# Optimization experiments

Hardware: AMD Instinct MI355X
Metric: run time of the kernel (lower is better)

Reference implementation:

```python
"""Hybrid decoder layer (Hymba-style parallel head groups) with two causal token mixers.

Each layer is a single mixer sub-layer with sandwich RMSNorm and adaLN conditioning:
  shift, scale, gate = split(W_ada silu(c) + b_ada)
  h   = RMSNorm_pre(x) * (1 + scale) + shift
  P   = h @ W_in   (one combined projection, columns partitioned among head groups)
  gMLP groups  : u * (tril(W_s) LN(v) + b) within 128-position chunks, times silu(gate_g)
  retention    : multi-scale decayed retention (chunkwise recurrent), GroupNorm, times silu(gate_r)
  y   = RMSNorm_post(concat(gmlp, retention) @ W_out)
  x  <- x + gate * y

Inputs : x (BATCH, SEQ, D_MODEL) f32, c (BATCH, D_MODEL) f32, positions (BATCH, SEQ) int32,
         per-layer parameters stacked along a leading DEPTH axis.
Output : (BATCH, SEQ, D_MODEL).
"""
import jax, jax.numpy as jnp
from jax import lax
import numpy as np

D_MODEL = 1024
BATCH = 16
SEQ = 2048
DEPTH = 1

CHUNK = 128
MIX_WIDTH = D_MODEL
GMLP_WIDTH = MIX_WIDTH // 2
GMLP_GROUP_DIM = 128
N_GMLP_GROUPS = GMLP_WIDTH // GMLP_GROUP_DIM
RET_WIDTH = MIX_WIDTH - GMLP_WIDTH
RET_HEAD_DIM = 128
N_RET_HEADS = RET_WIDTH // RET_HEAD_DIM
ROPE_THETA = 10000.0
EPS = 1e-6
PROJ_SIZES = [GMLP_WIDTH, GMLP_WIDTH, GMLP_WIDTH, RET_WIDTH, RET_WIDTH, RET_WIDTH, RET_WIDTH]
PROJ_WIDTH = sum(PROJ_SIZES)
PROJ_SPLITS = [int(i) for i in np.cumsum(PROJ_SIZES)[:-1]]


def rmsnorm(x, g):
    xf = x.astype(jnp.float32)
    y = xf * lax.rsqrt(jnp.mean(xf * xf, axis=-1, keepdims=True) + EPS)
    return (y * g.astype(jnp.float32)).astype(x.dtype)


def group_layernorm(x, g):
    xf = x.astype(jnp.float32)
    mu = jnp.mean(xf, axis=-1, keepdims=True)
    var = jnp.mean(jnp.square(xf - mu), axis=-1, keepdims=True)
    return ((xf - mu) * lax.rsqrt(var + EPS) * g.astype(jnp.float32)).astype(x.dtype)


def rotary(x, positions):
    half = x.shape[-1] // 2
    inv_freq = 1.0 / (ROPE_THETA ** (jnp.arange(half, dtype=jnp.float32) / half))
    ang = positions.astype(jnp.float32)[..., None] * inv_freq
    cos = jnp.cos(ang)[:, :, None, :].astype(x.dtype)
    sin = jnp.sin(ang)[:, :, None, :].astype(x.dtype)
    x1, x2 = x[..., :half], x[..., half:]
    return jnp.concatenate([x1 * cos - x2 * sin, x2 * cos + x1 * sin], axis=-1)


def gmlp_branch(u, v, gate, ln_g, w_s, b_s):
    B, S, _ = u.shape
    nc = S // CHUNK
    v = v.reshape(B, nc, CHUNK, N_GMLP_GROUPS, GMLP_GROUP_DIM)
    v = group_layernorm(v, ln_g.reshape(N_GMLP_GROUPS, GMLP_GROUP_DIM))
    causal = jnp.tril(jnp.ones((CHUNK, CHUNK), dtype=w_s.dtype))
    ws = w_s * causal[None]
    mixed = jnp.einsum('gts,bnsgd->bntgd', ws, v) + b_s.T[None, None, :, :, None]
    out = u.reshape(B, nc, CHUNK, N_GMLP_GROUPS, GMLP_GROUP_DIM) * mixed
    return out.reshape(B, S, GMLP_WIDTH) * jax.nn.silu(gate)


def retention_branch(q, k, v, gate, positions, gn_g):
    B, S, _ = q.shape
    nc = S // CHUNK
    H, Dh = N_RET_HEADS, RET_HEAD_DIM
    q = rotary(q.reshape(B, S, H, Dh), positions)
    k = rotary(k.reshape(B, S, H, Dh), positions) * (Dh ** -0.5)
    v = v.reshape(B, S, H, Dh)
    q = q.reshape(B, nc, CHUNK, H, Dh)
    k = k.reshape(B, nc, CHUNK, H, Dh)
    v = v.reshape(B, nc, CHUNK, H, Dh)

    log_gamma = jnp.log(1.0 - 2.0 ** (-5.0 - jnp.arange(H, dtype=jnp.float32)))
    idx = jnp.arange(CHUNK, dtype=jnp.float32)
    diff = idx[:, None] - idx[None, :]
    decay_mask = jnp.where(diff[None] >= 0,
                           jnp.exp(jnp.maximum(diff, 0.0)[None] * log_gamma[:, None, None]),
                           0.0)

    scores = jnp.einsum('bnqhd,bnkhd->bnhqk', q, k) * decay_mask[None, None]
    intra = jnp.einsum('bnhqk,bnkhe->bnqhe', scores, v)

    k_decay = jnp.exp((CHUNK - 1.0 - idx)[:, None] * log_gamma[None, :])
    kv_chunk = jnp.einsum('bnkhd,bnkhe,kh->bnhde', k, v, k_decay)
    chunk_decay = jnp.exp(CHUNK * log_gamma)[None, :, None, None]

    def step(state, kv):
        return state * chunk_decay + kv, state

    init = jnp.zeros_like(kv_chunk[:, 0])
    _, states = lax.scan(step, init, jnp.moveaxis(kv_chunk, 1, 0))
    states = jnp.moveaxis(states, 0, 1)

    q_decay = jnp.exp((idx + 1.0)[:, None] * log_gamma[None, :])
    cross = jnp.einsum('bnqhd,bnhde,qh->bnqhe', q, states, q_decay)

    o = (intra + cross).reshape(B, S, H, Dh)
    o = group_layernorm(o, gn_g.reshape(H, Dh)).astype(gate.dtype)
    return o.reshape(B, S, RET_WIDTH) * jax.nn.silu(gate)


def hybrid_layer(x, c, positions, w_ada, b_ada, g_pre, w_in, gmlp_ln_g, gmlp_ws, gmlp_bs,
                 ret_gn_g, w_out, g_post):
    mod = jnp.einsum('bd,de->be', jax.nn.silu(c), w_ada) + b_ada
    shift, scale, gate = jnp.split(mod, 3, axis=-1)
    h = rmsnorm(x, g_pre) * (1.0 + scale[:, None, :]) + shift[:, None, :]
    proj = jnp.einsum('bsd,de->bse', h, w_in)
    gu, gv, gg, rq, rk, rv, rg = jnp.split(proj, PROJ_SPLITS, axis=-1)
    y_gmlp = gmlp_branch(gu, gv, gg, gmlp_ln_g, gmlp_ws, gmlp_bs)
    y_ret = retention_branch(rq, rk, rv, rg, positions, ret_gn_g)
    y = jnp.concatenate([y_gmlp, y_ret], axis=-1)
    y = rmsnorm(jnp.einsum('bsm,md->bsd', y, w_out), g_post)
    return x + gate[:, None, :] * y


def setup_inputs(seed: int = 0) -> dict:
    key = jax.random.key(seed)
    ks = jax.random.split(key, 14)
    f32 = jnp.float32
    x = jax.random.normal(ks[0], (BATCH, SEQ, D_MODEL), f32)
    c = jax.random.normal(ks[1], (BATCH, D_MODEL), f32)
    positions = jnp.broadcast_to(jnp.arange(SEQ, dtype=jnp.int32)[None, :], (BATCH, SEQ))
    w_ada = jax.random.normal(ks[2], (DEPTH, D_MODEL, 3 * D_MODEL), f32) * (0.5 * D_MODEL ** -0.5)
    b_ada = jax.random.normal(ks[3], (DEPTH, 3 * D_MODEL), f32) * 0.02
    g_pre = 1.0 + 0.02 * jax.random.normal(ks[4], (DEPTH, D_MODEL), f32)
    w_in = jax.random.normal(ks[5], (DEPTH, D_MODEL, PROJ_WIDTH), f32) * (D_MODEL ** -0.5)
    gmlp_ln_g = 1.0 + 0.02 * jax.random.normal(ks[6], (DEPTH, GMLP_WIDTH), f32)
    gmlp_ws = jax.random.normal(ks[7], (DEPTH, N_GMLP_GROUPS, CHUNK, CHUNK), f32) * (CHUNK ** -0.5)
    gmlp_bs = 1.0 + 0.02 * jax.random.normal(ks[8], (DEPTH, N_GMLP_GROUPS, CHUNK), f32)
    ret_gn_g = 1.0 + 0.02 * jax.random.normal(ks[9], (DEPTH, RET_WIDTH), f32)
    w_out = jax.random.normal(ks[10], (DEPTH, MIX_WIDTH, D_MODEL), f32) * (MIX_WIDTH ** -0.5)
    g_post = 1.0 + 0.02 * jax.random.normal(ks[11], (DEPTH, D_MODEL), f32)
    return {"x": x, "c": c, "positions": positions, "w_ada": w_ada, "b_ada": b_ada,
            "g_pre": g_pre, "w_in": w_in, "gmlp_ln_g": gmlp_ln_g, "gmlp_ws": gmlp_ws,
            "gmlp_bs": gmlp_bs, "ret_gn_g": ret_gn_g, "w_out": w_out, "g_post": g_post}


def reference(x, c, positions, w_ada, b_ada, g_pre, w_in, gmlp_ln_g, gmlp_ws, gmlp_bs,
              ret_gn_g, w_out, g_post):
    for layer in range(DEPTH):
        x = hybrid_layer(x, c, positions, w_ada[layer], b_ada[layer], g_pre[layer], w_in[layer],
                         gmlp_ln_g[layer], gmlp_ws[layer], gmlp_bs[layer], ret_gn_g[layer],
                         w_out[layer], g_post[layer])
    return x
```

## Files before the change

kernel.hip:

```cpp
#include <hip/hip_runtime.h>
#include <stdint.h>
#include <stdio.h>

typedef __attribute__((ext_vector_type(8))) short bf16x8;
typedef __attribute__((ext_vector_type(4))) float f32x4;
typedef unsigned short u16;
#define DEVFN __device__ __forceinline__
#define NTHREADS 512
#define LAS __attribute__((address_space(3)))

#define OFF_BAR    0ull
#define OFF_MOD    16384ull
#define OFF_WINF   262144ull
#define OFF_WOUTF  7602176ull
#define OFF_WS     9699328ull
#define OFF_H      16777216ull
#define OFF_Y      83886080ull
#define OFF_QD     150994944ull
#define OFF_SG     184549376ull
#define OFF_INTRA  218103808ull
#define OFF_KV     285212672ull
#define OFF_ST     OFF_KV
#define OFF_TAB    385875968ull
#define OFF_Z      (OFF_H + 33554432ull)

#define SM_SMALL   139264
#define SM_BARW    147456
#define SM_TOTAL   (147456 + 16)

struct P {
    const float* x; const float* c; const int* pos; const float* w_ada; const float* b_ada; const float* g_pre;
    const float* w_in; const float* ln_g; const float* gws; const float* gbs; const float* gn_g; const float* w_out;
    const float* g_post; float* out; char* ws;
    int ph_lo, ph_hi;
};

typedef __attribute__((ext_vector_type(2))) __bf16 bf2_t;
DEVFN u16 f2bf(float f) { return __builtin_bit_cast(u16, (__bf16)f); }
DEVFN float bf2f(u16 h) { return __uint_as_float(((uint32_t)h) << 16); }
DEVFN uint32_t pack2(float a, float b) { bf2_t v = {(__bf16)a, (__bf16)b}; return __builtin_bit_cast(uint32_t, v); }
DEVFN void lds_barrier() { asm volatile("s_waitcnt lgkmcnt(0)\n\ts_barrier" ::: "memory"); }
DEVFN uint2 pack4(float a, float b, float c, float d) { uint2 r; r.x = pack2(a, b); r.y = pack2(c, d); return r; }
DEVFN float silu(float x) { return x * __builtin_amdgcn_rcpf(1.0f + __expf(-x)); }
template <int CTRL> DEVFN float dppf(float v) { return __int_as_float(__builtin_amdgcn_update_dpp(0, __float_as_int(v), CTRL, 0xF, 0xF, true)); }
DEVFN float red16(float v) { v += dppf<0x128>(v); v += dppf<0x124>(v); v += dppf<0x4E>(v); v += dppf<0xB1>(v); return v; }
DEVFN float red4(float v) { v += dppf<0x4E>(v); v += dppf<0xB1>(v); return v; }
DEVFN float swap1(float v) { return __int_as_float(__builtin_amdgcn_update_dpp(0, __float_as_int(v), 0xB1, 0xF, 0xF, true)); }
DEVFN uint32_t pair_pack(float a, float b, int odd) {
    const float recv = swap1(odd ? a : b);
    return odd ? pack2(recv, b) : pack2(a, recv);
}
DEVFN int swz(int row, int chunk) { return row * 256 + ((chunk ^ (row & 15)) << 4); }
DEVFN bf16x8 frag(const char* base, int tile, int ks, int fr, int fq) {
    return *(const bf16x8*)(base + swz(tile * 16 + fr, ks * 4 + fq));
}
DEVFN f32x4 mfma16(bf16x8 a, bf16x8 b, f32x4 c) { return __builtin_amdgcn_mfma_f32_16x16x32_bf16(a, b, c, 0, 0, 0); }

#define XB_TMO      128
#define XB_XCNT(j)  (256  + 64 * (j))
#define XB_XSUB(j)  (1280 + 64 * (j))
#define XB_XGEN(j)  (2304 + 64 * (j))
#define XB_TOP      3328
#define XB_TOPGEN   3392
#define XCD_BAR_WORDS 3456
#define XB_SPIN_CAP (1u << 22)
DEVFN unsigned xb_ld(unsigned* p) { return __hip_atomic_load(p, __ATOMIC_RELAXED, __HIP_MEMORY_SCOPE_AGENT); }
DEVFN unsigned xb_add(unsigned* p, unsigned v) { return __hip_atomic_fetch_add(p, v, __ATOMIC_RELAXED, __HIP_MEMORY_SCOPE_AGENT); }
DEVFN unsigned xb_xcc_id() { return (unsigned)__builtin_amdgcn_s_getreg((3 << 11) | 20) & 0xFu; }
#define XB_SPIN(cond, bar) do { unsigned _sp = 0; while (cond) { __builtin_amdgcn_s_sleep(1); \
    if ((++_sp & 255u) == 0u) { if (xb_ld(&(bar)[XB_TMO])) break; if (_sp > XB_SPIN_CAP) { atomicAdd(&(bar)[XB_TMO], 1u); break; } } } } while (0)
struct XcdBarrier { unsigned* bar; unsigned x; volatile LAS unsigned* st; };
DEVFN XcdBarrier xcd_barrier_post(unsigned* bar, volatile LAS unsigned* st) {
    XcdBarrier b; b.bar = bar; b.x = xb_xcc_id(); b.st = st;
    if (threadIdx.x == 0) (void)xb_add(&bar[XB_XCNT(b.x)], 1u);
    return b;
}
DEVFN void xcd_barrier_complete(unsigned* bar, unsigned x, unsigned& nloc, unsigned& nx) {
    const unsigned G = gridDim.x * gridDim.y * gridDim.z;
    unsigned sum, cnt, mine, sp = 0u;
    for (;;) {
        sum = 0u; cnt = 0u; mine = 0u;
#pragma unroll
        for (unsigned j = 0; j < 16; ++j) { const unsigned c = xb_ld(&bar[XB_XCNT(j)]); sum += c; cnt += (c > 0u) ? 1u : 0u; mine = (j == x) ? c : mine; }
        if (sum == G) break;
        __builtin_amdgcn_s_sleep(1);
        if ((++sp & 255u) == 0u) { if (xb_ld(&bar[XB_TMO])) break; if (sp > XB_SPIN_CAP) { atomicAdd(&bar[XB_TMO], 1u); break; } }
    }
    nloc = mine > 0u ? mine : 1u; nx = cnt > 0u ? cnt : 1u;
}
DEVFN void xcd_barrier(const XcdBarrier& b) {
    asm volatile("s_waitcnt vmcnt(0)" ::: "memory");
    __syncthreads();
    if (threadIdx.x == 0) {
        unsigned* bar = b.bar;
        __builtin_amdgcn_s_waitcnt(0);
        unsigned nloc = b.st[0], nx = b.st[1];
        if (nloc == 0u) { xcd_barrier_complete(bar, b.x, nloc, nx); b.st[0] = nloc; b.st[1] = nx; }
        const unsigned old = xb_add(&bar[XB_XSUB(b.x)], 1u);
        const unsigned gen = old / nloc;
        if (old + 1u == (gen + 1u) * nloc) {
            __builtin_amdgcn_fence(__ATOMIC_RELEASE, "agent");
            asm volatile("s_waitcnt vmcnt(0)" ::: "memory");
            const unsigned og = xb_add(&bar[XB_TOP], 1u);
            const unsigned tg = og / nx;
            if (og + 1u == (tg + 1u) * nx) xb_add(&bar[XB_TOPGEN], 1u);
            else XB_SPIN(xb_ld(&bar[XB_TOPGEN]) == tg, bar);
            __builtin_amdgcn_fence(__ATOMIC_ACQUIRE, "agent");
            xb_add(&bar[XB_XGEN(b.x)], 1u);
            asm volatile("s_waitcnt vmcnt(0)" ::: "memory");
        } else {
            XB_SPIN(xb_ld(&bar[XB_XGEN(b.x)]) == gen, bar);
            __builtin_amdgcn_fence(__ATOMIC_ACQUIRE, "agent");
            asm volatile("s_waitcnt vmcnt(0)" ::: "memory");
        }
    }
    __syncthreads();
}

DEVFN int proj_feature(int j, int w, int nt, int c) {
    if (j < 4) return nt * 512 + j * 128 + w * 16 + c;
    const int hh = j - 4;
    if (nt < 2) return (c < 8 ? 1536 : 2048) + hh * 128 + nt * 64 + w * 8 + (c & 7);
    if (nt == 2) return 2560 + hh * 128 + w * 16 + c;
    return 3072 + hh * 128 + w * 16 + c;
}

DEVFN void phase0(const P& p, char* smem, int bid, int nb) {
    const int tid = threadIdx.x, lane = tid & 63, w = __builtin_amdgcn_readfirstlane(tid >> 6);
    const int N_MOD = 768, N_WIN = 896, N_WOUT = 256, N_WS = 16;
    const int NITEMS = N_MOD + N_WIN + N_WOUT + N_WS;
    for (int it = bid; it < NITEMS; it += nb) {
        if (it < N_MOD) {
            float* sc = (float*)smem;
            float* red = (float*)(smem + 65536);
            const int cg = it >> 3, ksp = it & 7, e0 = cg * 32, d0 = ksp * 128;
            lds_barrier();
            for (int i = tid; i < 2048; i += NTHREADS) sc[i] = silu(p.c[(i >> 7) * 1024 + d0 + (i & 127)]);
            lds_barrier();
            const int col = tid & 31, kg = tid >> 5;
            float wv[8];
#pragma unroll
            for (int q = 0; q < 8; ++q) wv[q] = p.w_ada[(size_t)(d0 + kg * 8 + q) * 3072 + e0 + col];
            float acc[16];
#pragma unroll
            for (int b = 0; b < 16; ++b) {
                float a = 0.f;
#pragma unroll
                for (int q = 0; q < 8; ++q) a += sc[b * 128 + kg * 8 + q] * wv[q];
                acc[b] = a;
            }
#pragma unroll
            for (int b = 0; b < 16; ++b) red[(kg * 16 + b) * 32 + col] = acc[b];
            lds_barrier();
            {
                const int b = tid >> 5;
                float s = (ksp == 0) ? p.b_ada[e0 + col] : 0.f;
#pragma unroll
                for (int k = 0; k < 16; ++k) s += red[(k * 16 + b) * 32 + col];
                atomicAdd((float*)(p.ws + OFF_MOD) + b * 3072 + e0 + col, s);
            }
        } else if (it < N_MOD + N_WIN) {
            const int F = (it - N_MOD) * 8 + w;
            int j, ww, ks, nt;
            if (F < 3072) { j = F / 768; int rem = F % 768; ww = rem / 96; int r2 = rem % 96; ks = r2 / 3; nt = r2 % 3; }
            else { int f2 = F - 3072; j = 4 + f2 / 1024; int rem = f2 % 1024; ww = rem / 128; int r2 = rem % 128; ks = r2 / 4; nt = r2 % 4; }
            const int f = proj_feature(j, ww, nt, lane & 15);
            const int k0 = ks * 32 + (lane >> 4) * 8;
            float v[8];
#pragma unroll
            for (int q = 0; q < 8; ++q) v[q] = p.w_in[(size_t)(k0 + q) * 3584 + f];
            uint4 o; o.x = pack2(v[0], v[1]); o.y = pack2(v[2], v[3]); o.z = pack2(v[4], v[5]); o.w = pack2(v[6], v[7]);
            ((uint4*)(p.ws + OFF_WINF))[(size_t)F * 64 + lane] = o;
        } else if (it < N_MOD + N_WIN + N_WOUT) {
            const int F = (it - N_MOD - N_WIN) * 8 + w;
            const int nt = F & 3, ks = (F >> 2) & 31, hw = F >> 7;
            const int n = hw * 64 + nt * 16 + (lane & 15);
            const int k0 = ks * 32 + (lane >> 4) * 8;
            float v[8];
#pragma unroll
            for (int q = 0; q < 8; ++q) v[q] = p.w_out[(size_t)(k0 + q) * 1024 + n];
            uint4 o; o.x = pack2(v[0], v[1]); o.y = pack2(v[2], v[3]); o.z = pack2(v[4], v[5]); o.w = pack2(v[6], v[7]);
            ((uint4*)(p.ws + OFF_WOUTF))[(size_t)F * 64 + lane] = o;
        } else {
            const int base = (it - N_MOD - N_WIN - N_WOUT) * 4096 + tid * 8;
            const int t = (base >> 7) & 127, s0 = base & 127;
            float v[8];
#pragma unroll
            for (int q = 0; q < 8; ++q) v[q] = (s0 + q <= t) ? p.gws[base + q] : 0.f;
            uint4 o; o.x = pack2(v[0], v[1]); o.y = pack2(v[2], v[3]); o.z = pack2(v[4], v[5]); o.w = pack2(v[6], v[7]);
            *(uint4*)((u16*)(p.ws + OFF_WS) + base) = o;
        }
    }
}

DEVFN void phase1(const P& p, int bid, int nb) {
    const int tid = threadIdx.x, lane = tid & 63, w = __builtin_amdgcn_readfirstlane(tid >> 6);
    const float* mod = (const float*)(p.ws + OFF_MOD);
    u16* H = (u16*)(p.ws + OFF_H);
    for (int rg = bid * 8 + w; rg < 2048; rg += nb * 8) {
        const int b = rg >> 7;

        float gs[16], sh[16];
#pragma unroll
        for (int i = 0; i < 4; ++i) {
            const int col = (i * 64 + lane) * 4;
            const float4 g = *(const float4*)(p.g_pre + col);
            const float4 s = *(const float4*)(mod + b * 3072 + 1024 + col);
            const float4 t = *(const float4*)(mod + b * 3072 + col);
            gs[i * 4 + 0] = g.x * (1.f + s.x); gs[i * 4 + 1] = g.y * (1.f + s.y); gs[i * 4 + 2] = g.z * (1.f + s.z); gs[i * 4 + 3] = g.w * (1.f + s.w);
            sh[i * 4 + 0] = t.x; sh[i * 4 + 1] = t.y; sh[i * 4 + 2] = t.z; sh[i * 4 + 3] = t.w;
        }
#pragma unroll 4
        for (int r = 0; r < 16; ++r) {
            const size_t row = (size_t)rg * 16 + r;
            const float4* xr = (const float4*)(p.x + row * 1024);
            float4 v[4];
#pragma unroll
            for (int i = 0; i < 4; ++i) v[i] = xr[i * 64 + lane];
            float ss = 0.f;
#pragma unroll
            for (int i = 0; i < 4; ++i) ss += v[i].x * v[i].x + v[i].y * v[i].y + v[i].z * v[i].z + v[i].w * v[i].w;
            ss = red16(ss); ss += __shfl_xor(ss, 16); ss += __shfl_xor(ss, 32);
            const float rs = rsqrtf(ss * (1.0f / 1024.0f) + 1e-6f);
#pragma unroll
            for (int i = 0; i < 4; ++i) {
                const uint2 o = pack4(v[i].x * rs * gs[i * 4 + 0] + sh[i * 4 + 0], v[i].y * rs * gs[i * 4 + 1] + sh[i * 4 + 1],
                                      v[i].z * rs * gs[i * 4 + 2] + sh[i * 4 + 2], v[i].w * rs * gs[i * 4 + 3] + sh[i * 4 + 3]);
                *(uint2*)(H + row * 1024 + (i * 64 + lane) * 4) = o;
            }
        }
    }
}

template <int NT>
DEVFN void gemm_step(const char* An, const char* Bn, const unsigned avo, const unsigned bvo, char* smem, const int cur, const int aw,
                     const int foff0, const int foff1, f32x4 (&acc)[8][NT], const bf16x8 (&bc)[2][NT], bf16x8 (&bn)[2][NT],
                     const uint4& w0, const uint4& w1, uint4& l0, uint4& l1) {
    {
        bf16x8 x0 = *(const bf16x8*)(smem + cur + foff0), x1 = *(const bf16x8*)(smem + cur + 2048 + foff0);
#pragma unroll
        for (int g = 0; g < 8; ++g) {
            const int ss = g >> 2, m0 = (g & 3) * 2;
            bf16x8 y0 = x0, y1 = x1;
            if (g < 7) {
                const int gn = g + 1, fo = (gn >> 2) ? foff1 : foff0, mn = (gn & 3) * 2;
                y0 = *(const bf16x8*)(smem + cur + mn * 2048 + fo);
                y1 = *(const bf16x8*)(smem + cur + (mn + 1) * 2048 + fo);
            }
            if (g == 0) l0 = *(const uint4*)(An + avo);
            if (g == 1) l1 = *(const uint4*)(An + (avo + 131072u));
            if (g < 2 * NT) bn[g / NT][g % NT] = *(const bf16x8*)(Bn + (bvo + (unsigned)(g * 1024)));
            __builtin_amdgcn_sched_barrier(0);
#pragma unroll
            for (int nt = 0; nt < NT; ++nt) {
                acc[m0][nt] = mfma16(x0, bc[ss][nt], acc[m0][nt]);
                acc[m0 + 1][nt] = mfma16(x1, bc[ss][nt], acc[m0 + 1][nt]);
            }
            x0 = y0; x1 = y1;
        }
    }
    __builtin_amdgcn_sched_barrier(0);
    *(uint4*)(smem + (cur ^ 16384) + aw) = w0;
    *(uint4*)(smem + (cur ^ 16384) + aw + 8192) = w1;
    lds_barrier();
}

template <int NT, bool PF = false>
DEVFN void gemm_core(const u16* __restrict__ A, const bf16x8* __restrict__ Bf, char* smem, f32x4 (&acc)[8][NT], const char* pf = nullptr) {
    int tid_ = threadIdx.x; asm volatile("" : "+v"(tid_));
    const int tid = tid_ & 511, lane = tid & 63;
    const int fr = lane & 15, fq = lane >> 4;
    const int ar = tid >> 3, ac = tid & 7;
    const char* Ab = (const char*)A;
    const char* Bb = (const char*)Bf;
    const unsigned avo = (unsigned)(ar * 2048 + ac * 16);
    const unsigned bvo = (unsigned)(lane * 16);
    const int aw = ar * 128 + ((ac ^ (ar & 7)) << 4);
    const int foff0 = fr * 128 + (((0 + fq) ^ (fr & 7)) << 4);
    const int foff1 = fr * 128 + (((4 + fq) ^ (fr & 7)) << 4);
#pragma unroll
    for (int mt = 0; mt < 8; ++mt)
#pragma unroll
        for (int nt = 0; nt < NT; ++nt) acc[mt][nt] = (f32x4){0.f, 0.f, 0.f, 0.f};
    uint4 ra0, ra1, rb0, rb1;
    {
        const uint4 a0 = *(const uint4*)(Ab + avo), a1 = *(const uint4*)(Ab + (avo + 131072u));
        rb0 = *(const uint4*)(Ab + 128 + avo); rb1 = *(const uint4*)(Ab + 128 + (avo + 131072u));
        *(uint4*)(smem + aw) = a0;
        *(uint4*)(smem + aw + 8192) = a1;
    }
    bf16x8 b0[2][NT], b1[2][NT];
#pragma unroll
    for (int ss = 0; ss < 2; ++ss)
#pragma unroll
        for (int nt = 0; nt < NT; ++nt) b0[ss][nt] = *(const bf16x8*)(Bb + (bvo + (unsigned)((ss * NT + nt) * 1024)));
    lds_barrier();
    const unsigned pfo = (unsigned)(((tid >> 6) * 64 + lane) * 64);
    float pfv = 0.f;
#pragma unroll 1
    for (int k2 = 0; k2 < 8; ++k2) {
        if (PF) {
            asm volatile("" :: "v"(pfv));
            const float t0 = *(const float*)(pf + (pfo + (unsigned)(k2 * 65536)));
            const float t1 = *(const float*)(pf + (pfo + (unsigned)(k2 * 65536 + 32768)));
            pfv = t0 + t1;
        }
        const int n1 = 2 * k2 + 1;
        const int n2 = k2 < 7 ? 2 * k2 + 2 : 15;
        const int n3 = k2 < 7 ? 2 * k2 + 3 : 15;
        gemm_step<NT>(Ab + n2 * 128, Bb + n1 * (2 * NT * 1024), avo, bvo, smem, 0, aw, foff0, foff1, acc, b0, b1, rb0, rb1, ra0, ra1);
        gemm_step<NT>(Ab + n3 * 128, Bb + n2 * (2 * NT * 1024), avo, bvo, smem, 16384, aw, foff0, foff1, acc, b1, b0, ra0, ra1, rb0, rb1);
    }
    if (PF) asm volatile("" :: "v"(pfv));
}

#define G_VS   0
#define G_VLT  69632
#define G_WS   102400
#define G_Y    0
DEVFN void item_gmlp(const P& p, char* smem, int chunk, int g) {
    int tid_ = threadIdx.x; asm volatile("" : "+v"(tid_)); const int tid = tid_ & 511, lane = tid & 63, w = __builtin_amdgcn_readfirstlane(tid >> 6), fr = lane & 15, fq = lane >> 4;
    float* stats = (float*)(smem + SM_SMALL);
    float* bsv = (float*)(smem + SM_SMALL + 1024);
    if (tid < 128) bsv[tid] = p.gbs[g * 128 + tid];
    f32x4 acc[8][3];
    const u16* A = (const u16*)(p.ws + OFF_H) + (size_t)chunk * 128 * 1024;
    const bf16x8* Bf = (const bf16x8*)(p.ws + OFF_WINF) + ((size_t)g * 768 + w * 96) * 64;
    gemm_core<3>(A, Bf, smem, acc);
    const int d = w * 16 + fr;
    {
        float* VS = (float*)(smem + G_VS);
#pragma unroll
        for (int mt = 0; mt < 8; ++mt)
#pragma unroll
            for (int r = 0; r < 4; ++r) VS[(mt * 16 + fq * 4 + r) * 132 + d] = acc[mt][1][r];
        const uint4* wsg = (const uint4*)((const u16*)(p.ws + OFF_WS) + g * 16384);
#pragma unroll
        for (int i = 0; i < 4; ++i) {
            const int row = (tid >> 4) + 32 * i, ch = tid & 15;
            *(uint4*)(smem + G_WS + swz(row, ch)) = wsg[row * 16 + ch];
        }
    }
    lds_barrier();
    {
        const float* VS = (const float*)(smem + G_VS);
        const int row = tid >> 2, q = tid & 3;
        float v[32];
#pragma unroll
        for (int i = 0; i < 8; ++i) {
            const float4 t4 = *(const float4*)(VS + row * 132 + q * 32 + i * 4);
            v[i * 4 + 0] = t4.x; v[i * 4 + 1] = t4.y; v[i * 4 + 2] = t4.z; v[i * 4 + 3] = t4.w;
        }
        float s = 0.f;
#pragma unroll
        for (int i = 0; i < 32; ++i) s += v[i];
        s = red4(s);
        const float mean = s * (1.0f / 128.0f);
        float q2 = 0.f;
#pragma unroll
        for (int i = 0; i < 32; ++i) { const float dv = v[i] - mean; q2 += dv * dv; }
        q2 = red4(q2);
        if (q == 0) { stats[row * 2] = mean; stats[row * 2 + 1] = rsqrtf(q2 * (1.0f / 128.0f) + 1e-6f); }
    }
    lds_barrier();
    {
        const float lg = p.ln_g[g * 128 + d];
#pragma unroll
        for (int mt = 0; mt < 8; ++mt) {
            const int s0 = mt * 16 + fq * 4;
            float o[4];
#pragma unroll
            for (int r = 0; r < 4; ++r) {
                const float2 st = *(const float2*)(stats + (s0 + r) * 2);
                o[r] = (acc[mt][1][r] - st.x) * st.y * lg;
            }
            *(uint2*)(smem + G_VLT + swz(d, s0 >> 3) + (s0 & 7) * 2) = pack4(o[0], o[1], o[2], o[3]);
        }
    }
    lds_barrier();
    {
        bf16x8 bv[4];
#pragma unroll
        for (int ks = 0; ks < 4; ++ks) bv[ks] = frag(smem + G_VLT, w, ks, fr, fq);
#pragma unroll
        for (int mt = 0; mt < 8; ++mt) {
            f32x4 m = (f32x4){0.f, 0.f, 0.f, 0.f};
#pragma unroll
            for (int ks = 0; ks < 4; ++ks)
                if (ks * 32 <= mt * 16 + 15) m = mfma16(frag(smem + G_WS, mt, ks, fr, fq), bv[ks], m);
#pragma unroll
            for (int r = 0; r < 4; ++r) {
                const int t = mt * 16 + fq * 4 + r;
                const float o = acc[mt][0][r] * (m[r] + bsv[t]) * silu(acc[mt][2][r]);
                *(u16*)(smem + G_Y + t * 272 + d * 2) = f2bf(o);
            }
        }
    }
    lds_barrier();
    {
        u16* Y = (u16*)(p.ws + OFF_Y) + (size_t)chunk * 128 * 1024 + g * 128;
#pragma unroll
        for (int i = 0; i < 4; ++i) {
            const int row = (tid >> 4) + 32 * i, ch = tid & 15;
            *(uint4*)(Y + (size_t)row * 1024 + ch * 8) = *(const uint4*)(smem + G_Y + row * 272 + ch * 16);
        }
    }
    lds_barrier();
}

#define R_Q   0
#define R_K   32768
#define R_KT  65536
#define R_VT  98304
DEVFN void item_ret(const P& p, char* smem, int chunk, int hh) {
    int tid_ = threadIdx.x; asm volatile("" : "+v"(tid_)); const int tid = tid_ & 511, lane = tid & 63, w = __builtin_amdgcn_readfirstlane(tid >> 6), fr = lane & 15, fq = lane >> 4;
    float* posf = (float*)(smem + SM_SMALL);
    float* kdec = posf + 128;
    float* qdec = posf + 256;
    const float lg = __logf(1.0f - exp2f(-5.0f - (float)hh));
    if (tid < 128) {
        posf[tid] = (float)p.pos[chunk * 128 + tid];
        kdec[tid] = expf((float)(127 - tid) * lg);
        qdec[tid] = expf((float)(tid + 1) * lg);
    }
    f32x4 acc[8][4];
    const u16* A = (const u16*)(p.ws + OFF_H) + (size_t)chunk * 128 * 1024;
    const bf16x8* Bf = (const bf16x8*)(p.ws + OFF_WINF) + ((size_t)3072 + hh * 1024 + w * 128) * 64;
    gemm_core<4>(A, Bf, smem, acc);
    const size_t base = (size_t)(chunk * 4 + hh) * 16384;
    const int odd = fr & 1;
    {
        const int isk = fr >> 3, d = w * 8 + (fr & 7), de = d & ~1;
        const float scale = isk ? 0.08838834764831845f : 1.0f;
        const float invf = 1.0f / powf(10000.0f, (float)d * (1.0f / 64.0f));
        char* RX = smem + (isk ? R_K : R_Q);
        const int e = w * 16 + fr;
        char* sgb = (char*)((u16*)(p.ws + OFF_SG) + base + w * 16);
        const unsigned lo = (unsigned)((fq * 4 + odd) * 256 + (fr & ~1) * 2);
#pragma unroll
        for (int mt = 0; mt < 8; ++mt) {
            const int t0 = mt * 16 + fq * 4;
            float r1[4], r2[4];
#pragma unroll
            for (int r = 0; r < 4; ++r) {
                const float rev = (posf[t0 + r] * invf) * 0.15915494309189535f;
                const float frv = rev - floorf(rev);
                const float cs = __builtin_amdgcn_cosf(frv) * scale, sn = __builtin_amdgcn_sinf(frv) * scale;
                const float x1 = acc[mt][0][r], x2 = acc[mt][1][r];
                r1[r] = x1 * cs - x2 * sn; r2[r] = x2 * cs + x1 * sn;
            }
            if (isk) {
                const float4 kd = *(const float4*)(kdec + t0);
                *(uint2*)(smem + R_KT + swz(d, t0 >> 3) + (t0 & 7) * 2) = pack4(r1[0] * kd.x, r1[1] * kd.y, r1[2] * kd.z, r1[3] * kd.w);
                *(uint2*)(smem + R_KT + swz(d + 64, t0 >> 3) + (t0 & 7) * 2) = pack4(r2[0] * kd.x, r2[1] * kd.y, r2[2] * kd.z, r2[3] * kd.w);
            }
#pragma unroll
            for (int rp = 0; rp < 2; ++rp) {
                const int tr = t0 + rp * 2 + odd;
                *(uint32_t*)(RX + swz(tr, de >> 3) + (de & 7) * 2) = pair_pack(r1[rp * 2], r1[rp * 2 + 1], odd);
                *(uint32_t*)(RX + swz(tr, (de + 64) >> 3) + (de & 7) * 2) = pair_pack(r2[rp * 2], r2[rp * 2 + 1], odd);
            }
            *(uint2*)(smem + R_VT + swz(e, t0 >> 3) + (t0 & 7) * 2) = pack4(acc[mt][2][0], acc[mt][2][1], acc[mt][2][2], acc[mt][2][3]);
#pragma unroll
            for (int rp = 0; rp < 2; ++rp)
                *(uint32_t*)(sgb + (lo + (unsigned)(mt * 4096 + rp * 512))) = pair_pack(silu(acc[mt][3][rp * 2]), silu(acc[mt][3][rp * 2 + 1]), odd);
        }
    }
    lds_barrier();
    uint2 sreg[8];
    {
        u16* qd = (u16*)(p.ws + OFF_QD) + base;
#pragma unroll
        for (int i = 0; i < 4; ++i) {
            const int row = (tid >> 4) + 32 * i, ch = tid & 15;
            const uint4 v = *(const uint4*)(smem + R_Q + swz(row, ch));
            const float f = qdec[row];
            uint4 o;
            o.x = pack2(bf2f((u16)(v.x & 0xffff)) * f, bf2f((u16)(v.x >> 16)) * f);
            o.y = pack2(bf2f((u16)(v.y & 0xffff)) * f, bf2f((u16)(v.y >> 16)) * f);
            o.z = pack2(bf2f((u16)(v.z & 0xffff)) * f, bf2f((u16)(v.z >> 16)) * f);
            o.w = pack2(bf2f((u16)(v.w & 0xffff)) * f, bf2f((u16)(v.w >> 16)) * f);
            *(uint4*)(qd + row * 128 + ch * 8) = o;
        }
        f32x4 kv[8], sa[8];
#pragma unroll
        for (int nt = 0; nt < 8; ++nt) { kv[nt] = (f32x4){0.f, 0.f, 0.f, 0.f}; sa[nt] = (f32x4){0.f, 0.f, 0.f, 0.f}; }
#pragma unroll
        for (int ks = 0; ks < 4; ++ks) {
            const bf16x8 av = frag(smem + R_VT, w, ks, fr, fq);
            const bf16x8 ak = frag(smem + R_K, w, ks, fr, fq);
#pragma unroll
            for (int nt = 0; nt < 8; ++nt) {
                kv[nt] = mfma16(av, frag(smem + R_KT, nt, ks, fr, fq), kv[nt]);
                if (nt >= w) sa[nt] = mfma16(ak, frag(smem + R_Q, nt, ks, fr, fq), sa[nt]);
            }
        }
        char* kvb = (char*)((u16*)(p.ws + OFF_KV) + base + w * 2048);
        const unsigned lo = (unsigned)((fq * 4 + odd) * 256 + (fr & ~1) * 2);
#pragma unroll
        for (int nt = 0; nt < 8; ++nt)
#pragma unroll
            for (int rp = 0; rp < 2; ++rp)
                *(uint32_t*)(kvb + (lo + (unsigned)(rp * 512 + nt * 32))) = pair_pack(kv[nt][rp * 2], kv[nt][rp * 2 + 1], odd);
#pragma unroll
        for (int nt = 0; nt < 8; ++nt) {
            const int t = nt * 16 + fr, s0 = w * 16 + fq * 4;
            float o[4];
#pragma unroll
            for (int r = 0; r < 4; ++r) {
                const int s = s0 + r;
                o[r] = (t >= s) ? sa[nt][r] * __expf((float)(t - s) * lg) : 0.f;
            }
            sreg[nt] = pack4(o[0], o[1], o[2], o[3]);
        }
    }
    lds_barrier();
    {
        const int s0 = w * 16 + fq * 4;
#pragma unroll
        for (int nt = 0; nt < 8; ++nt) *(uint2*)(smem + R_KT + swz(nt * 16 + fr, s0 >> 3) + (s0 & 7) * 2) = sreg[nt];
    }
    lds_barrier();
    {
        f32x4 ia[8];
#pragma unroll
        for (int nt = 0; nt < 8; ++nt) ia[nt] = (f32x4){0.f, 0.f, 0.f, 0.f};
#pragma unroll
        for (int ks = 0; ks < 4; ++ks)
            if (ks * 32 <= w * 16 + 15) {
                const bf16x8 af = frag(smem + R_KT, w, ks, fr, fq);
#pragma unroll
                for (int nt = 0; nt < 8; ++nt) ia[nt] = mfma16(af, frag(smem + R_VT, nt, ks, fr, fq), ia[nt]);
            }
        char* igb = (char*)((u16*)(p.ws + OFF_INTRA) + base + w * 2048);
        const unsigned lo = (unsigned)((fq * 4 + odd) * 256 + (fr & ~1) * 2);
#pragma unroll
        for (int nt = 0; nt < 8; ++nt)
#pragma unroll
            for (int rp = 0; rp < 2; ++rp)
                *(uint32_t*)(igb + (lo + (unsigned)(rp * 512 + nt * 32))) = pair_pack(ia[nt][rp * 2], ia[nt][rp * 2 + 1], odd);
    }
    lds_barrier();
}

DEVFN void phase2(const P& p, char* smem, int bid, int nb) {
    for (int it = bid; it < 2048; it += nb) {
        const int chunk = it & 255, i8 = it >> 8, grp = (chunk >> 3) & 1;
        const int j = (i8 >> 1) + (((i8 & 1) ^ grp) << 2);
        if (j < 4) item_gmlp(p, smem, chunk, j);
        else item_ret(p, smem, chunk, j - 4);
    }
}

DEVFN void phase3(const P& p, int bid, int nb) {
    const u16* KV = (const u16*)(p.ws + OFF_KV);
    u16* ST = (u16*)(p.ws + OFF_ST);
    for (int i = bid * NTHREADS + threadIdx.x; i < 262144; i += nb * NTHREADS) {
        const int bh = i >> 12, b = bh >> 2, h = bh & 3, off = (i & 4095) * 4;
        const float lg = __logf(1.0f - exp2f(-5.0f - (float)h));
        const float cd = expf(128.0f * lg);
        uint2 kv[15];
#pragma unroll
        for (int n = 0; n < 15; ++n) kv[n] = *(const uint2*)(KV + (size_t)((b * 16 + n) * 4 + h) * 16384 + off);
        float4 st = make_float4(0.f, 0.f, 0.f, 0.f);
#pragma unroll
        for (int n = 0; n < 16; ++n) {
            *(uint2*)(ST + (size_t)((b * 16 + n) * 4 + h) * 16384 + off) = pack4(st.x, st.y, st.z, st.w);
            if (n < 15) {
                st.x = st.x * cd + bf2f((u16)(kv[n].x & 0xffff)); st.y = st.y * cd + bf2f((u16)(kv[n].x >> 16));
                st.z = st.z * cd + bf2f((u16)(kv[n].y & 0xffff)); st.w = st.w * cd + bf2f((u16)(kv[n].y >> 16));
            }
        }
    }
}

DEVFN void phase45(const P& p, char* smem, int bid, int nb) {
    for (int chunk = bid; chunk < 256; chunk += nb) {
        int tid_ = threadIdx.x; asm volatile("" : "+v"(tid_));
        const int tid = tid_ & 511, lane = tid & 63, w = __builtin_amdgcn_readfirstlane(tid >> 6), fr = lane & 15, fq = lane >> 4;
        const int b = chunk >> 4, odd = fr & 1;
        u16* Yg = (u16*)(p.ws + OFF_Y) + (size_t)chunk * 128 * 1024;
        {
            char* igs = smem + 32768 + w * 13056;
            char* sgs = igs + 4352;
            char* ys = igs + 8704;
            const unsigned so = (unsigned)((tid >> 4) * 256 + (tid & 15) * 16);
            const unsigned wo = (unsigned)((w * 16 + (lane >> 4)) * 256 + (lane & 15) * 16);
            const unsigned qo = (unsigned)((w * 16 + fr) * 256 + fq * 16);
            uint4 stR0, stR1, stR2, stR3, igR0, igR1, igR2, igR3, sgR0, sgR1, sgR2, sgR3;
            bf16x8 qa0, qa1, qa2, qa3;
#define P4_LOADS(HB) { \
                const char* stg = p.ws + OFF_ST + (HB); const char* igg = p.ws + OFF_INTRA + (HB); const char* sgg = p.ws + OFF_SG + (HB); const char* qdg = p.ws + OFF_QD + (HB); \
                stR0 = *(const uint4*)(stg + so); stR1 = *(const uint4*)(stg + (so + 8192u)); stR2 = *(const uint4*)(stg + (so + 16384u)); stR3 = *(const uint4*)(stg + (so + 24576u)); \
                igR0 = *(const uint4*)(igg + wo); igR1 = *(const uint4*)(igg + (wo + 1024u)); igR2 = *(const uint4*)(igg + (wo + 2048u)); igR3 = *(const uint4*)(igg + (wo + 3072u)); \
                sgR0 = *(const uint4*)(sgg + wo); sgR1 = *(const uint4*)(sgg + (wo + 1024u)); sgR2 = *(const uint4*)(sgg + (wo + 2048u)); sgR3 = *(const uint4*)(sgg + (wo + 3072u)); \
                qa0 = *(const bf16x8*)(qdg + qo); qa1 = *(const bf16x8*)(qdg + (qo + 64u)); qa2 = *(const bf16x8*)(qdg + (qo + 128u)); qa3 = *(const bf16x8*)(qdg + (qo + 192u)); }
            P4_LOADS((size_t)(chunk * 4) * 32768)
#pragma unroll
            for (int hh = 0; hh < 4; ++hh) {
                {
                    const int sr = tid >> 4, sc = tid & 15, wr = lane >> 4, wc = (lane & 15) * 16;
                    *(uint4*)(smem + swz(sr, sc)) = stR0; *(uint4*)(smem + swz(sr + 32, sc)) = stR1;
                    *(uint4*)(smem + swz(sr + 64, sc)) = stR2; *(uint4*)(smem + swz(sr + 96, sc)) = stR3;
                    *(uint4*)(igs + wr * 272 + wc) = igR0; *(uint4*)(igs + (wr + 4) * 272 + wc) = igR1;
                    *(uint4*)(igs + (wr + 8) * 272 + wc) = igR2; *(uint4*)(igs + (wr + 12) * 272 + wc) = igR3;
                    *(uint4*)(sgs + wr * 272 + wc) = sgR0; *(uint4*)(sgs + (wr + 4) * 272 + wc) = sgR1;
                    *(uint4*)(sgs + (wr + 8) * 272 + wc) = sgR2; *(uint4*)(sgs + (wr + 12) * 272 + wc) = sgR3;
                }
                lds_barrier();
                bf16x8 qc[4];
                qc[0] = qa0; qc[1] = qa1; qc[2] = qa2; qc[3] = qa3;
                P4_LOADS((size_t)(chunk * 4 + (hh < 3 ? hh + 1 : 3)) * 32768)
                f32x4 o[8];
#pragma unroll
                for (int nt = 0; nt < 8; ++nt) {
                    o[nt] = (f32x4){0.f, 0.f, 0.f, 0.f};
#pragma unroll
                    for (int ks = 0; ks < 4; ++ks) o[nt] = mfma16(qc[ks], frag(smem, nt, ks, fr, fq), o[nt]);
                }
#pragma unroll
                for (int nt = 0; nt < 8; ++nt)
#pragma unroll
                    for (int r = 0; r < 4; ++r) o[nt][r] += bf2f(*(const u16*)(igs + (fq * 4 + r) * 272 + (nt * 16 + fr) * 2));
                float gng[8];
#pragma unroll
                for (int nt = 0; nt < 8; ++nt) gng[nt] = p.gn_g[hh * 128 + nt * 16 + fr];
#pragma unroll
                for (int rp = 0; rp < 2; ++rp) {
                    float yv[2][8];
#pragma unroll
                    for (int r2 = 0; r2 < 2; ++r2) {
                        const int r = rp * 2 + r2;
                        float s = 0.f;
#pragma unroll
                        for (int nt = 0; nt < 8; ++nt) s += o[nt][r];
                        s = red16(s);
                        const float mean = s * (1.0f / 128.0f);
                        float q2 = 0.f;
#pragma unroll
                        for (int nt = 0; nt < 8; ++nt) { const float dv = o[nt][r] - mean; q2 += dv * dv; }
                        q2 = red16(q2);
                        const float rstd = rsqrtf(q2 * (1.0f / 128.0f) + 1e-6f);
#pragma unroll
                        for (int nt = 0; nt < 8; ++nt) {
                            const float gv = bf2f(*(const u16*)(sgs + (fq * 4 + r) * 272 + (nt * 16 + fr) * 2));
                            yv[r2][nt] = (o[nt][r] - mean) * rstd * gng[nt] * gv;
                        }
                    }
#pragma unroll
                    for (int nt = 0; nt < 8; ++nt)
                        *(uint32_t*)(ys + (fq * 4 + rp * 2 + odd) * 272 + (nt * 16 + (fr & ~1)) * 2) = pair_pack(yv[0][nt], yv[1][nt], odd);
                }
                asm volatile("s_waitcnt lgkmcnt(0)" ::: "memory");
                char* yo = (char*)(Yg + (size_t)(w * 16) * 1024 + 512 + hh * 128);
#pragma unroll
                for (int i = 0; i < 4; ++i) {
                    const int row = (lane >> 4) + 4 * i, ch = lane & 15;
                    *(uint4*)(yo + (unsigned)(row * 2048 + ch * 16)) = *(const uint4*)(ys + row * 272 + ch * 16);
                }
                lds_barrier();
            }
        }
        __threadfence_block();
        __syncthreads();
        float* part = (float*)(smem + SM_SMALL);
        float* rsv = (float*)(smem + 65536);
        f32x4 acc[8][4];
        char* outb = (char*)(p.out + (size_t)chunk * 128 * 1024 + w * 64);
        const char* xb = (const char*)(p.x + (size_t)chunk * 128 * 1024 + w * 64);
        const unsigned oo = (unsigned)(fq * 16384 + fr * 4);
        u16* Zg = (u16*)(p.ws + OFF_Z) + (size_t)chunk * 128 * 512;
#define ROWSQ(HF) \
        _Pragma("unroll") for (int mt = 0; mt < 8; ++mt) \
        _Pragma("unroll") for (int r = 0; r < 4; ++r) { \
            float s = 0.f; \
            _Pragma("unroll") for (int nt = 0; nt < 4; ++nt) s += acc[mt][nt][r] * acc[mt][nt][r]; \
            s = red16(s); \
            if (fr == 0) part[((HF) * 8 + w) * 128 + mt * 16 + fq * 4 + r] = s; \
        }
        {
            const bf16x8* Bf = (const bf16x8*)(p.ws + OFF_WOUTF) + ((size_t)(0 * 8 + w) * 128) * 64;
            gemm_core<4, true>(Yg, Bf, smem, acc, (const char*)(p.x + (size_t)chunk * 128 * 1024));
            ROWSQ(0)
            char* zb = (char*)(Zg + w * 64);
            const unsigned zo = (unsigned)((fq * 4 + odd) * 1024 + (fr & ~1) * 2);
#pragma unroll
            for (int mt = 0; mt < 8; ++mt) {
                char* zm = zb + mt * 16384;
#pragma unroll
                for (int nt = 0; nt < 4; ++nt)
#pragma unroll
                    for (int rp = 0; rp < 2; ++rp)
                        *(uint32_t*)(zm + (zo + (unsigned)(rp * 2048 + nt * 32))) = pair_pack(acc[mt][nt][rp * 2], acc[mt][nt][rp * 2 + 1], odd);
            }
        }
        {
            const bf16x8* Bf = (const bf16x8*)(p.ws + OFF_WOUTF) + ((size_t)(1 * 8 + w) * 128) * 64;
            gemm_core<4>(Yg, Bf, smem, acc);
            ROWSQ(1)
        }
        __syncthreads();
        if (tid < 128) {
            float s = 0.f;
#pragma unroll
            for (int k = 0; k < 16; ++k) s += part[k * 128 + tid];
            rsv[tid] = rsqrtf(s * (1.0f / 1024.0f) + 1e-6f);
        }
        lds_barrier();
        const float* gate = (const float*)(p.ws + OFF_MOD) + b * 3072 + 2048;
        {
            float gg[4];
#pragma unroll
            for (int nt = 0; nt < 4; ++nt) { const int col = 512 + w * 64 + nt * 16 + fr; gg[nt] = gate[col] * p.g_post[col]; }
#pragma unroll
            for (int mt = 0; mt < 8; ++mt)
#pragma unroll
                for (int r = 0; r < 4; ++r) {
                    const float rs = rsv[mt * 16 + fq * 4 + r];
                    char* ob = outb + (mt * 16 + r) * 4096 + 2048;
                    const char* xr = xb + (mt * 16 + r) * 4096 + 2048;
#pragma unroll
                    for (int nt = 0; nt < 4; ++nt)
                        *(float*)(ob + (oo + (unsigned)(nt * 64))) = *(const float*)(xr + (oo + (unsigned)(nt * 64))) + gg[nt] * acc[mt][nt][r] * rs;
                }
        }
        {
            const int c8 = (tid & 63) * 8, r0 = tid >> 6;
            float gq[8];
            {
                const float4 g0 = *(const float4*)(gate + c8), g1 = *(const float4*)(gate + c8 + 4);
                const float4 p0 = *(const float4*)(p.g_post + c8), p1 = *(const float4*)(p.g_post + c8 + 4);
                gq[0] = g0.x * p0.x; gq[1] = g0.y * p0.y; gq[2] = g0.z * p0.z; gq[3] = g0.w * p0.w;
                gq[4] = g1.x * p1.x; gq[5] = g1.y * p1.y; gq[6] = g1.z * p1.z; gq[7] = g1.w * p1.w;
            }
            char* ob = (char*)(p.out + (size_t)chunk * 128 * 1024);
            const char* xr = (const char*)(p.x + (size_t)chunk * 128 * 1024);
            const char* zr = (const char*)Zg;
            const unsigned vo = (unsigned)(r0 * 4096 + c8 * 4), vz = (unsigned)(r0 * 1024 + c8 * 2);
#pragma unroll 4
            for (int i = 0; i < 16; ++i) {
                const uint4 z = *(const uint4*)(zr + (vz + (unsigned)(i * 8192)));
                const float4 x0 = *(const float4*)(xr + (vo + (unsigned)(i * 32768)));
                const float4 x1 = *(const float4*)(xr + (vo + (unsigned)(i * 32768 + 16)));
                const float rs = rsv[i * 8 + r0];
                float4 o0, o1;
                o0.x = x0.x + gq[0] * bf2f((u16)(z.x & 0xffff)) * rs; o0.y = x0.y + gq[1] * bf2f((u16)(z.x >> 16)) * rs;
                o0.z = x0.z + gq[2] * bf2f((u16)(z.y & 0xffff)) * rs; o0.w = x0.w + gq[3] * bf2f((u16)(z.y >> 16)) * rs;
                o1.x = x1.x + gq[4] * bf2f((u16)(z.z & 0xffff)) * rs; o1.y = x1.y + gq[5] * bf2f((u16)(z.z >> 16)) * rs;
                o1.z = x1.z + gq[6] * bf2f((u16)(z.w & 0xffff)) * rs; o1.w = x1.w + gq[7] * bf2f((u16)(z.w >> 16)) * rs;
                *(float4*)(ob + (vo + (unsigned)(i * 32768))) = o0;
                *(float4*)(ob + (vo + (unsigned)(i * 32768 + 16))) = o1;
            }
        }
        lds_barrier();
    }
}

#ifndef N_LAUNCHES
#define N_LAUNCHES 1
#endif

#if N_LAUNCHES == 1
__global__ void __launch_bounds__(NTHREADS) fwd(P p) {
    __shared__ __attribute__((aligned(16))) char smem[SM_TOTAL];
    const int bid = blockIdx.x, nb = gridDim.x;
    if (threadIdx.x == 0) *(uint4*)(smem + SM_BARW) = make_uint4(0u, 0u, 0u, 0u);
    __syncthreads();
    XcdBarrier xb = xcd_barrier_post((unsigned*)(p.ws + OFF_BAR), (volatile LAS unsigned*)(smem + SM_BARW));
#ifndef REP0
#define REP0 1
#define REP1 1
#define REP2 1
#define REP3 1
#define REP4 1
#endif
#pragma unroll 1
    for (int i = 0; i < REP0; ++i) phase0(p, smem, bid, nb);
    xcd_barrier(xb);
#pragma unroll 1
    for (int i = 0; i < REP1; ++i) phase1(p, bid, nb);
    xcd_barrier(xb);
#pragma unroll 1
    for (int i = 0; i < REP2; ++i) phase2(p, smem, bid, nb);
    xcd_barrier(xb);
#pragma unroll 1
    for (int i = 0; i < REP3; ++i) phase3(p, bid, nb);
    xcd_barrier(xb);
#pragma unroll 1
    for (int i = 0; i < REP4; ++i) phase45(p, smem, bid, nb);
}
#else
__global__ void __launch_bounds__(NTHREADS) k_phase0(P p) { __shared__ __attribute__((aligned(16))) char smem[SM_TOTAL]; phase0(p, smem, blockIdx.x, gridDim.x); }
__global__ void __launch_bounds__(NTHREADS) k_phase1(P p) { phase1(p, blockIdx.x, gridDim.x); }
__global__ void __launch_bounds__(NTHREADS) k_phase2(P p) { __shared__ __attribute__((aligned(16))) char smem[SM_TOTAL]; phase2(p, smem, blockIdx.x, gridDim.x); }
__global__ void __launch_bounds__(NTHREADS) k_phase3(P p) { phase3(p, blockIdx.x, gridDim.x); }
__global__ void __launch_bounds__(NTHREADS) k_phase45(P p) { __shared__ __attribute__((aligned(16))) char smem[SM_TOTAL]; phase45(p, smem, blockIdx.x, gridDim.x); }
#endif

extern "C" void kernel_launch(void* const* d_in, const int* in_sizes, int n_in, void* d_out, int out_size, void* d_ws, size_t ws_size,
                              hipStream_t stream) {
    P p{};
    p.x = (const float*)d_in[0]; p.c = (const float*)d_in[1]; p.pos = (const int*)d_in[2]; p.w_ada = (const float*)d_in[3];
    p.b_ada = (const float*)d_in[4]; p.g_pre = (const float*)d_in[5]; p.w_in = (const float*)d_in[6]; p.ln_g = (const float*)d_in[7];
    p.gws = (const float*)d_in[8]; p.gbs = (const float*)d_in[9]; p.gn_g = (const float*)d_in[10]; p.w_out = (const float*)d_in[11];
    p.g_post = (const float*)d_in[12]; p.out = (float*)d_out; p.ws = (char*)d_ws;
    p.ph_lo = 0; p.ph_hi = 5;
    const int grid = 256;
#if N_LAUNCHES == 1
    (void)hipMemsetAsync((char*)d_ws + OFF_BAR, 0, OFF_MOD + 16 * 3072 * 4, stream);
    void* args[] = {&p};
    hipError_t e = hipLaunchCooperativeKernel((const void*)fwd, dim3(grid), dim3(NTHREADS), args, 0, stream);
    if (e != hipSuccess) fprintf(stderr, "cooperative launch failed: %s\n", hipGetErrorString(e));
#else
    hipLaunchKernelGGL(k_phase0, dim3(grid), dim3(NTHREADS), 0, stream, p);
    hipLaunchKernelGGL(k_phase1, dim3(grid), dim3(NTHREADS), 0, stream, p);
    hipLaunchKernelGGL(k_phase2, dim3(grid), dim3(NTHREADS), 0, stream, p);
    hipLaunchKernelGGL(k_phase3, dim3(grid), dim3(NTHREADS), 0, stream, p);
    hipLaunchKernelGGL(k_phase45, dim3(grid), dim3(NTHREADS), 0, stream, p);
#endif
}
```

Baseline: 637.1 us.

## Batch weight repacking loads, prefetch Y into cache, pair output stores, size grid by CU count

Moves the W_in/W_out bf16 repacking out of the per-item loop into a separate warp-strided loop. Each warp now issues four features' worth of strided loads before converting, so more memory requests are in flight. Adds a dummy load of Yg in the retention loop to warm the cache ahead of the next stage. Rewrites the retention-half output epilogue to exchange values between lanes (swap1) so each lane writes float2 instead of scalar floats. Sets the grid from the device CU count, capped at 256, instead of a fixed 256. These changes trade extra index arithmetic and cross-lane shuffles for better memory-level parallelism and wider stores.

After: 628.2 us. About the same (-1.4%).

```diff
diff --git a/kernel.hip b/kernel.hip
--- a/kernel.hip
+++ b/kernel.hip
@@ -127,7 +127,7 @@
 
 DEVFN void phase0(const P& p, char* smem, int bid, int nb) {
     const int tid = threadIdx.x, lane = tid & 63, w = __builtin_amdgcn_readfirstlane(tid >> 6);
-    const int N_MOD = 768, N_WIN = 896, N_WOUT = 256, N_WS = 16;
+    const int N_MOD = 768, N_WIN = 0, N_WOUT = 0, N_WS = 16;
     const int NITEMS = N_MOD + N_WIN + N_WOUT + N_WS;
     for (int it = bid; it < NITEMS; it += nb) {
         if (it < N_MOD) {
@@ -159,28 +159,6 @@
                 for (int k = 0; k < 16; ++k) s += red[(k * 16 + b) * 32 + col];
                 atomicAdd((float*)(p.ws + OFF_MOD) + b * 3072 + e0 + col, s);
             }
-        } else if (it < N_MOD + N_WIN) {
-            const int F = (it - N_MOD) * 8 + w;
-            int j, ww, ks, nt;
-            if (F < 3072) { j = F / 768; int rem = F % 768; ww = rem / 96; int r2 = rem % 96; ks = r2 / 3; nt = r2 % 3; }
-            else { int f2 = F - 3072; j = 4 + f2 / 1024; int rem = f2 % 1024; ww = rem / 128; int r2 = rem % 128; ks = r2 / 4; nt = r2 % 4; }
-            const int f = proj_feature(j, ww, nt, lane & 15);
-            const int k0 = ks * 32 + (lane >> 4) * 8;
-            float v[8];
-#pragma unroll
-            for (int q = 0; q < 8; ++q) v[q] = p.w_in[(size_t)(k0 + q) * 3584 + f];
-            uint4 o; o.x = pack2(v[0], v[1]); o.y = pack2(v[2], v[3]); o.z = pack2(v[4], v[5]); o.w = pack2(v[6], v[7]);
-            ((uint4*)(p.ws + OFF_WINF))[(size_t)F * 64 + lane] = o;
-        } else if (it < N_MOD + N_WIN + N_WOUT) {
-            const int F = (it - N_MOD - N_WIN) * 8 + w;
-            const int nt = F & 3, ks = (F >> 2) & 31, hw = F >> 7;
-            const int n = hw * 64 + nt * 16 + (lane & 15);
-            const int k0 = ks * 32 + (lane >> 4) * 8;
-            float v[8];
-#pragma unroll
-            for (int q = 0; q < 8; ++q) v[q] = p.w_out[(size_t)(k0 + q) * 1024 + n];
-            uint4 o; o.x = pack2(v[0], v[1]); o.y = pack2(v[2], v[3]); o.z = pack2(v[4], v[5]); o.w = pack2(v[6], v[7]);
-            ((uint4*)(p.ws + OFF_WOUTF))[(size_t)F * 64 + lane] = o;
         } else {
             const int base = (it - N_MOD - N_WIN - N_WOUT) * 4096 + tid * 8;
             const int t = (base >> 7) & 127, s0 = base & 127;
@@ -189,6 +167,40 @@
             for (int q = 0; q < 8; ++q) v[q] = (s0 + q <= t) ? p.gws[base + q] : 0.f;
             uint4 o; o.x = pack2(v[0], v[1]); o.y = pack2(v[2], v[3]); o.z = pack2(v[4], v[5]); o.w = pack2(v[6], v[7]);
             *(uint4*)((u16*)(p.ws + OFF_WS) + base) = o;
+        }
+    }
+    {
+        const int TW = nb * 8, gw = bid * 8 + w;
+#pragma unroll 1
+        for (int f0 = gw; f0 < 9216; f0 += 4 * TW) {
+            float v[4][8];
+            const float* srcp[4]; int strd[4];
+#pragma unroll
+            for (int u = 0; u < 4; ++u) {
+                const int F = f0 + u * TW;
+                const int k0 = (lane >> 4) * 8;
+                if (F < 7168) {
+                    int j, ww, ks, nt;
+                    if (F < 3072) { j = F / 768; int rem = F % 768; ww = rem / 96; int r2 = rem % 96; ks = r2 / 3; nt = r2 % 3; }
+                    else { int f2 = F - 3072; j = 4 + f2 / 1024; int rem = f2 % 1024; ww = rem / 128; int r2 = rem % 128; ks = r2 / 4; nt = r2 % 4; }
+                    srcp[u] = p.w_in + (size_t)(ks * 32 + k0) * 3584 + proj_feature(j, ww, nt, lane & 15); strd[u] = 3584;
+                } else {
+                    const int G = (F < 9216 ? F : 9215) - 7168;
+                    const int nt = G & 3, ks = (G >> 2) & 31, hw = G >> 7;
+                    srcp[u] = p.w_out + (size_t)(ks * 32 + k0) * 1024 + hw * 64 + nt * 16 + (lane & 15); strd[u] = 1024;
+                }
+            }
+#pragma unroll
+            for (int u = 0; u < 4; ++u)
+#pragma unroll
+                for (int q = 0; q < 8; ++q) v[u][q] = srcp[u][(size_t)q * strd[u]];
+#pragma unroll
+            for (int u = 0; u < 4; ++u) {
+                const int F = f0 + u * TW;
+                uint4 o; o.x = pack2(v[u][0], v[u][1]); o.y = pack2(v[u][2], v[u][3]); o.z = pack2(v[u][4], v[u][5]); o.w = pack2(v[u][6], v[u][7]);
+                if (F < 7168) ((uint4*)(p.ws + OFF_WINF))[(size_t)F * 64 + lane] = o;
+                else if (F < 9216) ((uint4*)(p.ws + OFF_WOUTF))[(size_t)(F - 7168) * 64 + lane] = o;
+            }
         }
     }
 }
@@ -610,6 +622,11 @@
                 lds_barrier();
                 bf16x8 qc[4];
                 qc[0] = qa0; qc[1] = qa1; qc[2] = qa2; qc[3] = qa3;
+                {
+                    const int sct = hh * 512 + tid;
+                    const float tv = *(const float*)((const char*)Yg + (unsigned)((sct >> 4) * 2048 + (sct & 15) * 64));
+                    asm volatile("" :: "v"(tv));
+                }
                 P4_LOADS((size_t)(chunk * 4 + (hh < 3 ? hh + 1 : 3)) * 32768)
                 f32x4 o[8];
 #pragma unroll
@@ -712,16 +729,23 @@
             float gg[4];
 #pragma unroll
             for (int nt = 0; nt < 4; ++nt) { const int col = 512 + w * 64 + nt * 16 + fr; gg[nt] = gate[col] * p.g_post[col]; }
+            const unsigned po = (unsigned)((fq * 4 + odd) * 4096 + (fr & ~1) * 4);
 #pragma unroll
             for (int mt = 0; mt < 8; ++mt)
 #pragma unroll
-                for (int r = 0; r < 4; ++r) {
-                    const float rs = rsv[mt * 16 + fq * 4 + r];
-                    char* ob = outb + (mt * 16 + r) * 4096 + 2048;
-                    const char* xr = xb + (mt * 16 + r) * 4096 + 2048;
-#pragma unroll
-                    for (int nt = 0; nt < 4; ++nt)
-                        *(float*)(ob + (oo + (unsigned)(nt * 64))) = *(const float*)(xr + (oo + (unsigned)(nt * 64))) + gg[nt] * acc[mt][nt][r] * rs;
+                for (int rp = 0; rp < 2; ++rp) {
+                    const float rs0 = rsv[mt * 16 + fq * 4 + rp * 2], rs1 = rsv[mt * 16 + fq * 4 + rp * 2 + 1];
+                    char* ob = outb + (mt * 16 + rp * 2) * 4096 + 2048;
+                    const char* xr = xb + (mt * 16 + rp * 2) * 4096 + 2048;
+#pragma unroll
+                    for (int nt = 0; nt < 4; ++nt) {
+                        const float a = gg[nt] * acc[mt][nt][rp * 2] * rs0, b2 = gg[nt] * acc[mt][nt][rp * 2 + 1] * rs1;
+                        const float recv = swap1(odd ? a : b2);
+                        const float2 xv = *(const float2*)(xr + (po + (unsigned)(nt * 64)));
+                        float2 o;
+                        o.x = xv.x + (odd ? recv : a); o.y = xv.y + (odd ? b2 : recv);
+                        *(float2*)(ob + (po + (unsigned)(nt * 64))) = o;
+                    }
                 }
         }
         {
@@ -805,7 +829,8 @@
     p.gws = (const float*)d_in[8]; p.gbs = (const float*)d_in[9]; p.gn_g = (const float*)d_in[10]; p.w_out = (const float*)d_in[11];
     p.g_post = (const float*)d_in[12]; p.out = (float*)d_out; p.ws = (char*)d_ws;
     p.ph_lo = 0; p.ph_hi = 5;
-    const int grid = 256;
+    static int grid = 0;
+    if (!grid) { int dev = 0, cus = 0; if (hipGetDevice(&dev) == hipSuccess && hipDeviceGetAttribute(&cus, hipDeviceAttributeMultiprocessorCount, dev) == hipSuccess && cus > 0) grid = cus < 256 ? cus : 256; else grid = 256; }
 #if N_LAUNCHES == 1
     (void)hipMemsetAsync((char*)d_ws + OFF_BAR, 0, OFF_MOD + 16 * 3072 * 4, stream);
     void* args[] = {&p};
```
